# Kernel optimization log

Measured on AMD Instinct MI355X. Metric: run time of the kernel, lower is better.

Reference implementation:

```python
"""Hybrid conditioned decoder layer (1 layer) with parallel head groups.

Inputs:  x (BATCH, SEQ, D_MODEL) float32 residual stream, c (BATCH, D_MODEL) float32 conditioning.
Output:  (BATCH, SEQ, D_MODEL) float32.

Per layer (all sub-layers pre-RMSNorm, adaLN shift/scale/gate from c):
  x += 1/2 * g1 * SwiGLU_1(mod(norm(x)))                   (macaron half-step FFN)
  x += g2 * W_out [ DiffAttn_group ; RG-LRU_group ](mod(norm(x)))
  x += 1/2 * g3 * SwiGLU_2(mod(norm(x)))                   (macaron half-step FFN)
then one final RMSNorm. Both mixer groups read the output of ONE combined input
projection whose columns are partitioned among them; the group outputs are
concatenated over head groups and mixed by ONE output projection.
"""
import math
import jax, jax.numpy as jnp
from jax import lax

D_MODEL = 1024
BATCH = 4
SEQ = 8192
DEPTH = 1

D_MIX = D_MODEL
ATTN_HEADS = 4
ATTN_QK_DIM = 64
ATTN_V_DIM = 2 * ATTN_QK_DIM
ATTN_WIDTH = ATTN_HEADS * ATTN_V_DIM
ATTN_QK_WIDTH = 2 * ATTN_HEADS * ATTN_QK_DIM
RNN_WIDTH = D_MIX - ATTN_WIDTH
RNN_BLOCKS = 8
RNN_BLOCK_W = RNN_WIDTH // RNN_BLOCKS
CONV_WIDTH = 4
RG_LRU_C = 8.0
D_FF = 2816
N_BUCKETS = 32
MAX_DISTANCE = 128
Q_BLOCK = 128
NORM_EPS = 1e-6
N_MOD = 9
IN_SPLITS = (ATTN_QK_WIDTH, 2 * ATTN_QK_WIDTH, 2 * ATTN_QK_WIDTH + ATTN_WIDTH,
             2 * ATTN_QK_WIDTH + ATTN_WIDTH + RNN_WIDTH)
D_IN = 2 * ATTN_QK_WIDTH + ATTN_WIDTH + 2 * RNN_WIDTH


def rms_norm(x, g):
    xf = x.astype(jnp.float32)
    y = xf * lax.rsqrt(jnp.mean(xf * xf, axis=-1, keepdims=True) + NORM_EPS)
    return (y * g.astype(jnp.float32)).astype(x.dtype)


def modulate(h, shift, scale):
    return h * (1 + scale[:, None, :]) + shift[:, None, :]


def swiglu(h, w1, w3, w2):
    return jnp.einsum('bsf,fd->bsd', jax.nn.silu(h @ w1) * (h @ w3), w2)


def t5_bucket(rel):
    n = jnp.maximum(rel, 0)
    max_exact = N_BUCKETS // 2
    nf = jnp.maximum(n, 1).astype(jnp.float32)
    large = max_exact + (jnp.log(nf / max_exact) / math.log(MAX_DISTANCE / max_exact)
                         * (N_BUCKETS - max_exact)).astype(jnp.int32)
    large = jnp.minimum(large, N_BUCKETS - 1)
    return jnp.where(n < max_exact, n, large)


def diff_attention(q, k, v, rel_bias, lam):
    B, _, S, _ = q.shape
    scale = ATTN_QK_DIM ** -0.5
    kpos = jnp.arange(S, dtype=jnp.int32)

    def block(start):
        qb = lax.dynamic_slice_in_dim(q, start, Q_BLOCK, axis=2)
        s = jnp.einsum('bmqd,bmkd->bmqk', qb, k,
                       preferred_element_type=jnp.float32) * scale
        rel = (start + jnp.arange(Q_BLOCK, dtype=jnp.int32))[:, None] - kpos[None, :]
        bias = jnp.take(rel_bias, t5_bucket(rel), axis=0)
        s = s + jnp.transpose(bias, (2, 0, 1)).astype(jnp.float32)[None]
        s = jnp.where((rel >= 0)[None, None], s, -jnp.inf)
        p = jax.nn.softmax(s, axis=-1).reshape(B, ATTN_HEADS, 2, Q_BLOCK, S)
        a = p[:, :, 0] - lam * p[:, :, 1]
        return jnp.einsum('bhqk,bhkv->bhqv', a.astype(v.dtype), v)

    starts = jnp.arange(S // Q_BLOCK, dtype=jnp.int32) * Q_BLOCK
    o = lax.map(block, starts)
    return jnp.transpose(o, (1, 0, 3, 2, 4)).reshape(B, S, ATTN_HEADS, ATTN_V_DIM)


def causal_depthwise_conv(x, w, b):
    C = x.shape[-1]
    y = lax.conv_general_dilated(x, w[:, None, :], window_strides=(1,),
                                 padding=[(CONV_WIDTH - 1, 0)],
                                 dimension_numbers=('NWC', 'WIO', 'NWC'),
                                 feature_group_count=C)
    return y + b


def rg_lru(x, w_a, b_a, w_i, b_i, lam_L):
    B, S, C = x.shape
    xb = x.reshape(B, S, RNN_BLOCKS, RNN_BLOCK_W)
    r = jax.nn.sigmoid(jnp.einsum('bsnc,ncd->bsnd', xb, w_a).reshape(B, S, C) + b_a).astype(jnp.float32)
    i = jax.nn.sigmoid(jnp.einsum('bsnc,ncd->bsnd', xb, w_i).reshape(B, S, C) + b_i).astype(jnp.float32)
    log_a = RG_LRU_C * r * jax.nn.log_sigmoid(lam_L.astype(jnp.float32))
    a = jnp.exp(log_a)
    u = jnp.sqrt(-jnp.expm1(2.0 * log_a)) * (i * x.astype(jnp.float32))

    def combine(left, right):
        a1, b1 = left
        a2, b2 = right
        return a1 * a2, a2 * b1 + b2

    _, h = lax.associative_scan(combine, (a, u), axis=1)
    return h.astype(x.dtype)


def setup_inputs(seed: int = 0) -> dict:
    key = jax.random.key(seed)
    ks = jax.random.split(key, 32)
    f32 = jnp.float32
    nrm = lambda k, shape, s: jax.random.normal(k, shape, f32) * s
    u = jax.random.uniform(ks[21], (DEPTH, RNN_WIDTH), f32, 0.9, 0.999)
    s_a = u ** (1.0 / RG_LRU_C)
    lru_L = jnp.log(s_a) - jnp.log1p(-s_a)
    return {
        "x": nrm(ks[0], (BATCH, SEQ, D_MODEL), 1.0),
        "c": nrm(ks[1], (BATCH, D_MODEL), 1.0),
        "rel_bias": nrm(ks[2], (N_BUCKETS, 2 * ATTN_HEADS), 0.5),
        "ada_w": nrm(ks[3], (DEPTH, D_MODEL, N_MOD * D_MODEL), 0.5 * D_MODEL ** -0.5),
        "ada_b": nrm(ks[4], (DEPTH, N_MOD * D_MODEL), 0.02),
        "norm_g": 1.0 + nrm(ks[5], (DEPTH, 3, D_MODEL), 0.02),
        "ffn1_w1": nrm(ks[6], (DEPTH, D_MODEL, D_FF), D_MODEL ** -0.5),
        "ffn1_w3": nrm(ks[7], (DEPTH, D_MODEL, D_FF), D_MODEL ** -0.5),
        "ffn1_w2": nrm(ks[8], (DEPTH, D_FF, D_MODEL), D_FF ** -0.5),
        "w_in": nrm(ks[9], (DEPTH, D_MODEL, D_IN), D_MODEL ** -0.5),
        "lam_q1": nrm(ks[10], (DEPTH, ATTN_QK_DIM), 0.1),
        "lam_k1": nrm(ks[11], (DEPTH, ATTN_QK_DIM), 0.1),
        "lam_q2": nrm(ks[12], (DEPTH, ATTN_QK_DIM), 0.1),
        "lam_k2": nrm(ks[13], (DEPTH, ATTN_QK_DIM), 0.1),
        "subln_g": 1.0 + nrm(ks[14], (DEPTH, ATTN_V_DIM), 0.02),
        "conv_w": nrm(ks[15], (DEPTH, CONV_WIDTH, RNN_WIDTH), CONV_WIDTH ** -0.5),
        "conv_b": nrm(ks[16], (DEPTH, RNN_WIDTH), 0.01),
        "gate_a_w": nrm(ks[17], (DEPTH, RNN_BLOCKS, RNN_BLOCK_W, RNN_BLOCK_W), RNN_BLOCK_W ** -0.5),
        "gate_a_b": nrm(ks[18], (DEPTH, RNN_WIDTH), 0.01),
        "gate_i_w": nrm(ks[19], (DEPTH, RNN_BLOCKS, RNN_BLOCK_W, RNN_BLOCK_W), RNN_BLOCK_W ** -0.5),
        "gate_i_b": nrm(ks[20], (DEPTH, RNN_WIDTH), 0.01),
        "lru_L": lru_L,
        "w_out": nrm(ks[22], (DEPTH, D_MIX, D_MODEL), D_MIX ** -0.5),
        "ffn2_w1": nrm(ks[23], (DEPTH, D_MODEL, D_FF), D_MODEL ** -0.5),
        "ffn2_w3": nrm(ks[24], (DEPTH, D_MODEL, D_FF), D_MODEL ** -0.5),
        "ffn2_w2": nrm(ks[25], (DEPTH, D_FF, D_MODEL), D_FF ** -0.5),
        "final_g": 1.0 + nrm(ks[26], (D_MODEL,), 0.02),
    }


def reference(x, c, rel_bias, ada_w, ada_b, norm_g, ffn1_w1, ffn1_w3, ffn1_w2, w_in,
              lam_q1, lam_k1, lam_q2, lam_k2, subln_g, conv_w, conv_b,
              gate_a_w, gate_a_b, gate_i_w, gate_i_b, lru_L, w_out,
              ffn2_w1, ffn2_w3, ffn2_w2, final_g):
    B, S, _ = x.shape
    c_act = jax.nn.silu(c)
    for l in range(DEPTH):
        mod = jnp.einsum('bd,de->be', c_act, ada_w[l]) + ada_b[l]
        sh1, sc1, g1, sh2, sc2, g2, sh3, sc3, g3 = jnp.split(mod, N_MOD, axis=-1)

        h = modulate(rms_norm(x, norm_g[l, 0]), sh1, sc1)
        x = x + 0.5 * g1[:, None, :] * swiglu(h, ffn1_w1[l], ffn1_w3[l], ffn1_w2[l])

        h = modulate(rms_norm(x, norm_g[l, 1]), sh2, sc2)
        proj = h @ w_in[l]
        q, k, v, xr, gr = jnp.split(proj, IN_SPLITS, axis=-1)
        q = q.reshape(B, S, 2 * ATTN_HEADS, ATTN_QK_DIM).transpose(0, 2, 1, 3)
        k = k.reshape(B, S, 2 * ATTN_HEADS, ATTN_QK_DIM).transpose(0, 2, 1, 3)
        v = v.reshape(B, S, ATTN_HEADS, ATTN_V_DIM).transpose(0, 2, 1, 3)

        lambda_init = 0.8 - 0.6 * math.exp(-0.3 * l)
        lam = (jnp.exp(jnp.sum(lam_q1[l].astype(jnp.float32) * lam_k1[l].astype(jnp.float32)))
               - jnp.exp(jnp.sum(lam_q2[l].astype(jnp.float32) * lam_k2[l].astype(jnp.float32)))
               + lambda_init)
        o = diff_attention(q, k, v, rel_bias, lam)
        o = (rms_norm(o, subln_g[l]) * (1 - lambda_init)).reshape(B, S, ATTN_WIDTH)

        xr = causal_depthwise_conv(xr, conv_w[l], conv_b[l])
        hr = rg_lru(xr, gate_a_w[l], gate_a_b[l], gate_i_w[l], gate_i_b[l], lru_L[l])
        yr = hr * jax.nn.gelu(gr)

        mix = jnp.concatenate([o, yr], axis=-1) @ w_out[l]
        x = x + g2[:, None, :] * mix

        h = modulate(rms_norm(x, norm_g[l, 2]), sh3, sc3)
        x = x + 0.5 * g3[:, None, :] * swiglu(h, ffn2_w1[l], ffn2_w3[l], ffn2_w2[l])

    return rms_norm(x, final_g)
```

## Files before the change

### kernel.hip

```cpp
#include <hip/hip_runtime.h>
#include <cstdint>
#include <cstdio>
#include <cmath>

#ifndef MK_STAGE
#define MK_STAGE 4
#endif

constexpr int BATCH = 4, SEQ = 8192, DM = 1024, MTOK = BATCH * SEQ, DFF = 2816, DIN = 2560, NMOD = 9;
constexpr int PQ = 0, PK = 512, PV = 1024, PXR = 1536, PGR = 2048;
constexpr float LOG2E = 1.4426950408889634f;
constexpr float QSCALE = 0.125f * LOG2E;

#if MK_STAGE < 3
namespace nv {
constexpr int S = SEQ, D = DM;
typedef unsigned short bf16_t;
__device__ __forceinline__ float bf2f(bf16_t v) { return __uint_as_float(((unsigned)v) << 16); }
__device__ __forceinline__ bf16_t f2bf(float f) { unsigned u = __float_as_uint(f); return (bf16_t)((u + 0x7fffu + ((u >> 16) & 1u)) >> 16); }
__device__ __forceinline__ float sigmoidf_(float v) { return 1.f / (1.f + expf(-v)); }
__device__ __forceinline__ float gelu_tanh(float v) { const float u = 0.7978845608028654f * (v + 0.044715f * v * v * v); return 0.5f * v * (1.f + tanhf(u)); }
__device__ __forceinline__ float wave_sum(float v) {
#pragma unroll
    for (int o = 1; o < 64; o <<= 1) v += __shfl_xor(v, o);
// ... 280 lines not shown

namespace att {
typedef unsigned short bf16_t;
using bf16x8 = __attribute__((ext_vector_type(8))) short;
using s16x4 = __attribute__((ext_vector_type(4))) short;
using f32x16 = __attribute__((ext_vector_type(16))) float;
using u32x4 = __attribute__((ext_vector_type(4))) unsigned;
using f32x4v = __attribute__((ext_vector_type(4))) float;
#define ALAS __attribute__((address_space(3)))
typedef ALAS const char* lds_cptr;
typedef ALAS char* lds_ptr;
typedef short v4i16_t __attribute__((ext_vector_type(4)));
constexpr int QB = 128, KVBLK = 64, NQB = SEQ / QB;
constexpr int KSLOT = 16384, NSLOT = 3, TBLN = 384;
constexpr int L_K = 0, L_V = NSLOT * KSLOT, L_TBL = 2 * NSLOT * KSLOT, L_WSF = L_TBL + 2 * TBLN * 4, L_Q = L_WSF + 8 * 64 * 4, L_END = L_Q + 8 * 4096;
constexpr float THR = 8.f;
#define AMFMA(a, b, c) __builtin_amdgcn_mfma_f32_32x32x16_bf16(a, b, c, 0, 0, 0)
#define AWAIT_BAR(N) asm volatile("s_waitcnt vmcnt(" #N ") lgkmcnt(0)\n\ts_barrier" ::: "memory")
__device__ __forceinline__ int crow(int r, int hi) { return (r & 3) + 8 * (r >> 2) + 4 * hi; }
__device__ __forceinline__ void glds16(const void* gsrc, unsigned lds_dst) { unsigned keep;
    asm volatile("s_mov_b32 %0, m0\n\ts_mov_b32 m0, %2\n\ts_nop 0\n\tglobal_load_lds_dwordx4 %1, off\n\ts_mov_b32 m0, %0" : "=&s"(keep) : "v"(gsrc), "s"(lds_dst) : "memory"); }
__device__ __forceinline__ s16x4 vtr(lds_cptr p) { return __builtin_bit_cast(s16x4, __builtin_amdgcn_ds_read_tr16_b64_v4i16((ALAS v4i16_t*)p)); }
__device__ __forceinline__ unsigned cvtpk(float lo, float hi) { typedef float f2 __attribute__((ext_vector_type(2))); typedef __bf16 b2 __attribute__((ext_vector_type(2))); f2 v = {lo, hi}; b2 b = __builtin_convertvector(v, b2); return __builtin_bit_cast(unsigned, b); }
__device__ __forceinline__ bf16_t f2bf(float f) { unsigned u = __float_as_uint(f); return (bf16_t)((u + 0x7fffu + ((u >> 16) & 1u)) >> 16); }
__device__ __forceinline__ int t5_bucket(int n) { if (n < 16) return n; int l = 16 + (int)(logf((float)n / 16.f) / logf(8.f) * 16.f); return l < 31 ? l : 31; }
#define MX3(a, b, c) __builtin_fmaxf(__builtin_fmaxf((a), (b)), (c))
__device__ __forceinline__ float rowmax(const f32x16& p0, const f32x16& p1) {
    float a = MX3(p0[0], p0[1], p1[0]), b = MX3(p0[2], p0[3], p1[1]); a = MX3(a, p1[2], p1[3]);
#pragma unroll
    for (int r = 4; r < 16; r += 4) { a = MX3(a, p0[r], p0[r + 1]); b = MX3(b, p0[r + 2], p0[r + 3]); a = MX3(a, p1[r], p1[r + 1]); b = MX3(b, p1[r + 2], p1[r + 3]); }
    float m = __builtin_fmaxf(a, b); auto rr = __builtin_amdgcn_permlane32_swap(__float_as_uint(m), __float_as_uint(m), false, false);
    return __builtin_fmaxf(__uint_as_float(rr[0]), __uint_as_float(rr[1])); }

template <bool BAND>
__device__ __forceinline__ void tile(f32x16 (&o)[4], float& mhat, float& lreg, f32x16& negm, lds_cptr qp, lds_cptr kp, lds_cptr vp, const ALAS float* tb, ALAS float* wsf, bool first, float bfar, int r32, int hi) {
    bf16x8 kf[8], qr[4];
#pragma unroll
    for (int d0 = 0; d0 < 4; ++d0) qr[d0] = *(const ALAS bf16x8*)(qp + d0 * 1024);
#pragma unroll
    for (int d0 = 0; d0 < 4; ++d0) { kf[2 * d0] = *(const ALAS bf16x8*)(kp + d0 * 2048); kf[2 * d0 + 1] = *(const ALAS bf16x8*)(kp + d0 * 2048 + 512); }
    f32x16 C0 = AMFMA(kf[0], qr[0], negm), C1 = AMFMA(kf[1], qr[0], negm);
#pragma unroll
    for (int d0 = 1; d0 < 4; ++d0) { C0 = AMFMA(kf[2 * d0], qr[d0], C0); C1 = AMFMA(kf[2 * d0 + 1], qr[d0], C1); }
    if (BAND) {
#pragma unroll
        for (int r = 0; r < 16; ++r) { const int c = (r & 3) + 8 * (r >> 2); C0[r] += tb[-c]; C1[r] += tb[-c - 32]; }
    }
    const float rm = rowmax(C0, C1);
    if (first) {
        mhat = rm;
#pragma unroll
        for (int r = 0; r < 16; ++r) { C0[r] -= rm; C1[r] -= rm; negm[r] = bfar - mhat; }
    } else if (__any(rm > THR)) {
        const float dl = __builtin_fmaxf(rm, 0.f); mhat += dl;
#pragma unroll
        for (int r = 0; r < 16; ++r) { C0[r] -= dl; C1[r] -= dl; negm[r] = bfar - mhat; }
        const float f = __builtin_amdgcn_exp2f(-dl); lreg *= f;
        if (hi == 0) wsf[r32] = f;
#pragma unroll
        for (int r = 0; r < 16; ++r) { const float fr = wsf[crow(r, hi)];
#pragma unroll
            for (int d0 = 0; d0 < 4; ++d0) o[d0][r] *= fr; }
    }
    float sacc = 0.f;
#pragma unroll
    for (int r = 0; r < 16; ++r) { C0[r] = __builtin_amdgcn_exp2f(C0[r]); C1[r] = __builtin_amdgcn_exp2f(C1[r]); sacc += C0[r] + C1[r]; }
    lreg += sacc;
    u32x4 pw[4];
    pw[0] = (u32x4){cvtpk(C0[0], C0[1]), cvtpk(C0[2], C0[3]), cvtpk(C0[4], C0[5]), cvtpk(C0[6], C0[7])};
    pw[1] = (u32x4){cvtpk(C0[8], C0[9]), cvtpk(C0[10], C0[11]), cvtpk(C0[12], C0[13]), cvtpk(C0[14], C0[15])};
    pw[2] = (u32x4){cvtpk(C1[0], C1[1]), cvtpk(C1[2], C1[3]), cvtpk(C1[4], C1[5]), cvtpk(C1[6], C1[7])};
    pw[3] = (u32x4){cvtpk(C1[8], C1[9]), cvtpk(C1[10], C1[11]), cvtpk(C1[12], C1[13]), cvtpk(C1[14], C1[15])};
#pragma unroll
    for (int d0 = 0; d0 < 4; ++d0)
#pragma unroll
        for (int s = 0; s < 4; ++s) {
            const s16x4 lo = vtr(vp + d0 * 4096 + s * 1024), hh = vtr(vp + d0 * 4096 + s * 1024 + 512);
            const bf16x8 vf = (bf16x8){lo[0], lo[1], lo[2], lo[3], hh[0], hh[1], hh[2], hh[3]};
            o[d0] = AMFMA(__builtin_bit_cast(bf16x8, pw[s]), vf, o[d0]);
            if (s == 3) __builtin_amdgcn_sched_barrier(0);
        }
}

__device__ __forceinline__ void unit(int b, int h, int qb, const bf16_t* __restrict__ P, bf16_t* mix, const float* relb, float lam, const float* subln, char* shm) {
    int tid_ = threadIdx.x; asm volatile("" : "+v"(tid_));
    const int tid = tid_, lane = tid & 63, r32 = lane & 31, hi = lane >> 5; const int wid = __builtin_amdgcn_readfirstlane(tid >> 6), mp = wid >> 2, wq = wid & 3;
    const long rowbase = (long)b * SEQ; const int q0 = qb * QB, NT = 2 * qb + 2;
    const unsigned lds0 = (unsigned)(uintptr_t)shm; const lds_ptr shm3 = (lds_ptr)shm;
    ALAS float* tbl = (ALAS float*)(shm3 + L_TBL); ALAS float* wsf = (ALAS float*)(shm3 + L_WSF) + wid * 64;
    for (int i = tid; i < 2 * TBLN; i += 512) { const int mm = i / TBLN, rel = (i - mm * TBLN) - 128; float v = -INFINITY;
        if (rel >= 0) v = (relb[t5_bucket(rel) * 8 + 2 * h + mm] - relb[31 * 8 + 2 * h + mm]) * LOG2E;
        tbl[i] = v; }
    const float bfar = relb[31 * 8 + 2 * h + mp] * LOG2E;
    const bf16_t* Pb = P + rowbase * DIN;
    const bf16_t* ksrc = Pb + (long)lane * DIN + PK + (2 * h) * 64 + wid * 8;
    const bf16_t* vsrc = Pb + (long)(16 * (wid & 3) + (lane >> 2)) * DIN + PV + h * 128 + (wid >> 2) * 32 + (lane & 3) * 8;
    const unsigned kdst = lds0 + L_K + wid * 1024, vdst = lds0 + L_V + wid * 1024;
#define ADMA(t, slot) do { const long go_ = (long)(t) * KVBLK * DIN; \
        glds16(ksrc + go_, (unsigned)__builtin_amdgcn_readfirstlane(kdst + (slot))); glds16(ksrc + go_ + 64, (unsigned)__builtin_amdgcn_readfirstlane(kdst + (slot) + 8192)); \
        glds16(vsrc + go_, (unsigned)__builtin_amdgcn_readfirstlane(vdst + (slot))); glds16(vsrc + go_ + 64, (unsigned)__builtin_amdgcn_readfirstlane(vdst + (slot) + 8192)); } while (0)
    const lds_cptr kp0 = (lds_cptr)shm3 + L_K + mp * 8192 + hi * 1024 + r32 * 16;
    const lds_cptr vp0 = (lds_cptr)shm3 + L_V + ((lane >> 4) & 1) * 32 + (lane & 3) * 8 + (4 * hi + ((lane & 15) >> 2)) * 64;
    const lds_ptr qp0 = shm3 + L_Q + wid * 4096 + lane * 16;
    { const bf16_t* Qw = Pb + (long)(q0 + 32 * wq + r32) * DIN + PQ + (2 * h + mp) * 64 + hi * 8;
#pragma unroll
      for (int d0 = 0; d0 < 4; ++d0) *(ALAS bf16x8*)(qp0 + d0 * 1024) = *reinterpret_cast<const bf16x8*>(Qw + d0 * 16); }
    ADMA(0, 0); ADMA(1, KSLOT);
    f32x16 o[4]; o[0] = f32x16{}; o[1] = f32x16{}; o[2] = f32x16{}; o[3] = f32x16{};
    float mhat = 0.f, lreg = 0.f; f32x16 negm;
#pragma unroll
    for (int r = 0; r < 16; ++r) negm[r] = bfar;
    const int qabs = q0 + 32 * wq + r32;
    const ALAS float* tbq = tbl + mp * TBLN + (qabs + 128 - 4 * hi);
    int sl = 0, sln = 2 * KSLOT;
    const int tband = NT > 4 ? NT - 4 : 0;
    int t = 0;
// ... 61 lines not shown
using f32x16 = __attribute__((ext_vector_type(16))) float;
using f32x4 = __attribute__((ext_vector_type(4))) float;
using u32x4 = __attribute__((ext_vector_type(4))) unsigned;
typedef float f32x2g __attribute__((ext_vector_type(2)));
constexpr int TC = 64, NCH = SEQ / TC, XROW = 68, WAVE_LDS = 64 * XROW * 4;
__device__ __forceinline__ float sigm(float v) { return __builtin_amdgcn_rcpf(1.f + __expf(-v)); }
__device__ __forceinline__ float lo16(unsigned w) { return __uint_as_float(w << 16); }
__device__ __forceinline__ float hi16(unsigned w) { return __uint_as_float(w & 0xffff0000u); }
template <bool FINAL>
__device__ __forceinline__ void chunk(int b, int c, const bf16_t* __restrict__ P, const bf16_t* __restrict__ WaT, const bf16_t* __restrict__ WiT, const float* ba, const float* bi, const float* Lp,
                                      const float* cw, const float* cb, f32x2g* agg, bf16_t* mix, char* shm) {
    int tid_ = threadIdx.x; asm volatile("" : "+v"(tid_));
    const int tid = tid_, lane = tid & 63, r32 = lane & 31, hi = lane >> 5; const int n = __builtin_amdgcn_readfirstlane(tid >> 6);
    ALAS float* xcs = (ALAS float*)((att::lds_ptr)shm + n * WAVE_LDS);
    const long row0 = (long)b * SEQ + (long)c * TC; const int t0 = c * TC;
    bf16x8 afr[2][4];
#pragma unroll
    for (int tb = 0; tb < 2; ++tb) { const int tok = 32 * tb + r32;
#pragma unroll
        for (int s = 0; s < 4; ++s) { const int chl = 16 * s + 8 * hi, gch = n * 64 + chl;
            f32x4 a0 = *(const f32x4*)(cb + gch), a1 = *(const f32x4*)(cb + gch + 4);
#pragma unroll
            for (int j = 0; j < 4; ++j) {
                if (t0 + tok - 3 + j >= 0) {
                    const u32x4 raw = *(const u32x4*)(P + (row0 + tok - 3 + j) * DIN + PXR + gch);
                    const f32x4 w0 = *(const f32x4*)(cw + j * 512 + gch), w1 = *(const f32x4*)(cw + j * 512 + gch + 4);
                    a0[0] += w0[0] * lo16(raw.x); a0[1] += w0[1] * hi16(raw.x); a0[2] += w0[2] * lo16(raw.y); a0[3] += w0[3] * hi16(raw.y);
                    a1[0] += w1[0] * lo16(raw.z); a1[1] += w1[1] * hi16(raw.z); a1[2] += w1[2] * lo16(raw.w); a1[3] += w1[3] * hi16(raw.w);
                }
            }
            *(ALAS f32x4*)(xcs + tok * XROW + chl) = a0; *(ALAS f32x4*)(xcs + tok * XROW + chl + 4) = a1;
            const u32x4 pk = (u32x4){att::cvtpk(a0[0], a0[1]), att::cvtpk(a0[2], a0[3]), att::cvtpk(a1[0], a1[1]), att::cvtpk(a1[2], a1[3])};
            afr[tb][s] = __builtin_bit_cast(bf16x8, pk);
            __builtin_amdgcn_sched_barrier(0);
        } }
#pragma unroll
    for (int nb = 0; nb < 2; ++nb) {
        const int ch = n * 64 + 32 * nb + r32;
        f32x16 ra[2], ri[2]; ra[0] = f32x16{}; ra[1] = f32x16{}; ri[0] = f32x16{}; ri[1] = f32x16{};
#pragma unroll
        for (int s = 0; s < 4; ++s) {
            const bf16x8 bfa = *(const bf16x8*)(WaT + (size_t)ch * 64 + 16 * s + 8 * hi), bfi = *(const bf16x8*)(WiT + (size_t)ch * 64 + 16 * s + 8 * hi);
#pragma unroll
            for (int tb = 0; tb < 2; ++tb) { ra[tb] = __builtin_amdgcn_mfma_f32_32x32x16_bf16(afr[tb][s], bfa, ra[tb], 0, 0, 0); ri[tb] = __builtin_amdgcn_mfma_f32_32x32x16_bf16(afr[tb][s], bfi, ri[tb], 0, 0, 0); }
        }
        const float bav = ba[ch], biv = bi[ch], c8 = -8.f * log1pf(expf(-Lp[ch]));
#pragma unroll
        for (int tb = 0; tb < 2; ++tb)
#pragma unroll
            for (int r = 0; r < 16; ++r) {
                const float xv = xcs[(32 * tb + att::crow(r, hi)) * XROW + 32 * nb + r32];
                const float rr = sigm(ra[tb][r] + bav), ii = sigm(ri[tb][r] + biv), la = c8 * rr;
                ra[tb][r] = __expf(la); ri[tb][r] = sqrtf(-expm1f(2.f * la)) * (ii * xv);
                if ((r & 3) == 3) __builtin_amdgcn_sched_barrier(0);
            }
        float hc = 0.f, atot = 1.f;
        if (FINAL) { const f32x2g* ag = agg + (size_t)b * NCH * 512 + ch; int cc = 0;
            for (; cc + 8 <= c; cc += 8) { f32x2g g[8];
#pragma unroll
                for (int i = 0; i < 8; ++i) g[i] = ag[(size_t)(cc + i) * 512];
#pragma unroll
                for (int i = 0; i < 8; ++i) hc = g[i].x * hc + g[i].y; }
            for (; cc < c; ++cc) { const f32x2g g = ag[(size_t)cc * 512]; hc = g.x * hc + g.y; } }
#pragma unroll
        for (int tb = 0; tb < 2; ++tb)
#pragma unroll
            for (int g4 = 0; g4 < 4; ++g4) {
                float A0[4], A1[4], U0[4], U1[4], k0[4], k1[4];
#pragma unroll
                for (int i = 0; i < 4; ++i) {
                    auto sa = __builtin_amdgcn_permlane32_swap(__float_as_uint(ra[tb][4 * g4 + i]), __float_as_uint(ra[tb][4 * g4 + i]), false, false);
                    auto su = __builtin_amdgcn_permlane32_swap(__float_as_uint(ri[tb][4 * g4 + i]), __float_as_uint(ri[tb][4 * g4 + i]), false, false);
                    A0[i] = __uint_as_float(sa[0]); A1[i] = __uint_as_float(sa[1]); U0[i] = __uint_as_float(su[0]); U1[i] = __uint_as_float(su[1]);
                }
#pragma unroll
                for (int i = 0; i < 4; ++i) { hc = A0[i] * hc + U0[i]; k0[i] = hc; atot *= A0[i]; }
#pragma unroll
                for (int i = 0; i < 4; ++i) { hc = A1[i] * hc + U1[i]; k1[i] = hc; atot *= A1[i]; }
                if (FINAL) {
#pragma unroll
                    for (int i = 0; i < 4; ++i) xcs[(32 * tb + 8 * g4 + 4 * hi + i) * XROW + 32 * nb + r32] = hi ? k1[i] : k0[i];
                }
                __builtin_amdgcn_sched_barrier(0);
            }
        if (!FINAL) { if (hi == 0) agg[((size_t)b * NCH + c) * 512 + ch] = (f32x2g){atot, hc}; }
    }
    if (FINAL) {
        const int c8 = (lane & 7) * 8; const bf16_t* gp = P + (row0 + (lane >> 3)) * DIN + PGR + n * 64 + c8; bf16_t* mp_ = mix + (row0 + (lane >> 3)) * DM + 512 + n * 64 + c8;
        const ALAS float* hp = xcs + (lane >> 3) * XROW + c8;
#pragma unroll 1
        for (int it = 0; it < 8; ++it) {
            const u32x4 raw = *(const u32x4*)gp; const f32x4 h0 = *(const ALAS f32x4*)hp, h1 = *(const ALAS f32x4*)(hp + 4);
            const float gvv[8] = {lo16(raw.x), hi16(raw.x), lo16(raw.y), hi16(raw.y), lo16(raw.z), hi16(raw.z), lo16(raw.w), hi16(raw.w)};
            const float hv[8] = {h0[0], h0[1], h0[2], h0[3], h1[0], h1[1], h1[2], h1[3]}; float y[8];
#pragma unroll
            for (int e = 0; e < 8; ++e) { const float gv = gvv[e], uu = 0.7978845608028654f * (gv + 0.044715f * gv * gv * gv); y[e] = hv[e] * gv * sigm(2.f * uu); }
// ... 115 lines not shown
    LDS_WAIT(); asm volatile("" ::: "memory");
    const int c = lane & 7;
#pragma unroll
    for (int j = 0; j < 4; ++j) { const int n = (lane >> 3) + 8 * j; const LAS float* s = scr + (8 * c) * 33 + n;
        v4u o; o.x = pk2(s[0 * 33], s[1 * 33]); o.y = pk2(s[2 * 33], s[3 * 33]); o.z = pk2(s[4 * 33], s[5 * 33]); o.w = pk2(s[6 * 33], s[7 * 33]);
        *(GAS v4u*)(WT + (size_t)(drow0 + n) * ldt + k0 + 8 * c) = o; }
    LDS_WAIT(); asm volatile("" ::: "memory");
}
struct Args { const float* in[27]; float* out; unsigned char* ws; int ph_lo, ph_hi, li, pad; };

__device__ __forceinline__ void normmod_row(const float* xrow, const float* g, const float* sh, const float* sc, bf16* orow, int lane) {
    const GAS f32x4* xr = (const GAS f32x4*)xrow + lane;
    f32x4 v[4]; float s2 = 0.f;
#pragma unroll
    for (int j = 0; j < 4; ++j) { v[j] = xr[64 * j]; s2 += (v[j].x * v[j].x + v[j].y * v[j].y) + (v[j].z * v[j].z + v[j].w * v[j].w); }
    const float rstd = rsqrtf(wave_sum(s2) * (1.f / DM) + 1e-6f);
    GAS unsigned long long* o8 = (GAS unsigned long long*)orow + lane;
#pragma unroll
    for (int j = 0; j < 4; ++j) { const f32x4 gg = ((const f32x4*)g)[lane + 64 * j], ss = ((const f32x4*)sc)[lane + 64 * j], hh = ((const f32x4*)sh)[lane + 64 * j];
        const f32x4 y = v[j] * rstd * gg * (ss + 1.f) + hh;
        o8[64 * j] = (unsigned long long)pk2(y.x, y.y) | ((unsigned long long)pk2(y.z, y.w) << 32); }
}
__device__ __forceinline__ void finalnorm_row(float* xrow, const float* g, int lane) {
    GAS f32x4* xr = (GAS f32x4*)xrow + lane;
    f32x4 v[4]; float s2 = 0.f;
#pragma unroll
    for (int j = 0; j < 4; ++j) { v[j] = xr[64 * j]; s2 += (v[j].x * v[j].x + v[j].y * v[j].y) + (v[j].z * v[j].z + v[j].w * v[j].w); }
    const float rstd = rsqrtf(wave_sum(s2) * (1.f / DM) + 1e-6f);
#pragma unroll
    for (int j = 0; j < 4; ++j) xr[64 * j] = v[j] * rstd * ((const f32x4*)g)[lane + 64 * j];
}

constexpr int NPH = 13;
__global__ void __launch_bounds__(NWAVES * 64, 2) mk_fwd(Args args) {
    extern __shared__ __attribute__((aligned(16))) unsigned char lds[];
    LAS unsigned char* const L = (LAS unsigned char*)lds;
    volatile LAS unsigned* const MISC = (volatile LAS unsigned*)(L + MISC_OFF);
    const int tid0 = threadIdx.x, wave = __builtin_amdgcn_readfirstlane(tid0 >> 6);
#define FRESH_TID() int tid = tid0; asm volatile("" : "+v"(tid)); const int lane = tid & 63
    const int G = gridDim.x; const int bx = blockIdx.x; const int vcu = (G % 8 == 0) ? (bx % 8) * (G / 8) + bx / 8 : bx;
    unsigned char* ws = args.ws;
    gu32* ctl = (gu32*)(ws + WS_CTL);
    const float* x = args.in[0]; const float* cnd = args.in[1]; const float* rel_bias = args.in[2]; const float* ada_w = args.in[3]; const float* ada_b = args.in[4]; const float* norm_g = args.in[5];
    const float* subln_g = args.in[14]; const float* conv_w = args.in[15]; const float* conv_b = args.in[16]; const float* gab = args.in[18]; const float* gib = args.in[20]; const float* lru_L = args.in[21];
    const float* final_g = args.in[26];
    float* out = args.out;
    float* mod = (float*)(ws + WS_MOD); float* lamp = (float*)(ws + WS_LAM);
    bf16* W13A = (bf16*)(ws + WS_W13A); bf16* W2A = (bf16*)(ws + WS_W2A); bf16* W13B = (bf16*)(ws + WS_W13B); bf16* W2B = (bf16*)(ws + WS_W2B);
    bf16* WIN = (bf16*)(ws + WS_WIN); bf16* WOUT = (bf16*)(ws + WS_WOUT); bf16* WAT = (bf16*)(ws + WS_WAT); bf16* WIT = (bf16*)(ws + WS_WIT);
    bf16* H = (bf16*)(ws + WS_H); bf16* U = (bf16*)(ws + WS_U); bf16* P = (bf16*)(ws + WS_U); bf16* MIX = (bf16*)(ws + WS_MIX);
    rg::f32x2g* AGG = (rg::f32x2g*)(ws + WS_AGG);
    for (int u = tid0; u < (LDS_BYTES - LDSCTL_OFF) / 4; u += NWAVES * 64) ((LAS unsigned*)(L + LDSCTL_OFF))[u] = 0u;
    __syncthreads();
    const int lo = args.ph_lo, hi = args.ph_hi;
    const bool multi = (hi - lo) > 1;
    XcdBarrier bar; bar.bar = (unsigned*)(ctl + CW_BAR) + args.li * XCD_BAR_WORDS; bar.x = 0; bar.st = nullptr;
    if (multi) bar = xcd_barrier_post((unsigned*)(ctl + CW_BAR) + args.li * XCD_BAR_WORDS, MISC + 8);
#define IN(k) (lo <= (k) && (k) < hi)
#define SEAM(k) do { if (IN(k) && IN((k) + 1)) xcd_barrier(bar); } while (0)
    const int gw = vcu * NWAVES + wave, NGW = G * NWAVES;

    if (IN(0)) {
        FRESH_TID();
        {
            LAS float* ca = (LAS float*)(L + RING_OFF); LAS float* red = ca + BATCH * DM;
            for (int i = tid; i < BATCH * DM; i += NWAVES * 64) { const float v = cnd[i]; ca[i] = v / (1.f + __expf(-v)); }
            __syncthreads();
            for (int cbk = bx; cbk < 256; cbk += G) {
#pragma unroll 1
                for (int cc = 0; cc < 3; ++cc) {
                    const int e0 = 36 * cbk + 12 * cc; float acc[4][12];
#pragma unroll
                    for (int b = 0; b < 4; ++b)
#pragma unroll
                        for (int j = 0; j < 12; ++j) acc[b][j] = 0.f;
#pragma unroll
                    for (int i = 0; i < 2; ++i) { const int d = tid + 512 * i; const f32x4* wp = (const f32x4*)(ada_w + (size_t)d * (NMOD * DM) + e0);
                        const f32x4 w0 = wp[0], w1 = wp[1], w2 = wp[2]; const float w[12] = {w0.x, w0.y, w0.z, w0.w, w1.x, w1.y, w1.z, w1.w, w2.x, w2.y, w2.z, w2.w};
#pragma unroll
                        for (int b = 0; b < 4; ++b) { const float cv = ca[b * DM + d];
#pragma unroll
                            for (int j = 0; j < 12; ++j) acc[b][j] += cv * w[j]; } }
#pragma unroll
                    for (int b = 0; b < 4; ++b)
#pragma unroll
                        for (int j = 0; j < 12; ++j) { const float s = wave_sum(acc[b][j]); if (lane == 0) red[wave * 144 + cc * 48 + b * 12 + j] = s; }
                }
                __syncthreads();
                if (tid < 144) { const int cc = tid / 48, b = (tid % 48) / 12, j = tid % 12, e = 36 * cbk + 12 * cc + j; float s = ada_b[e];
#pragma unroll
                    for (int w = 0; w < 8; ++w) s += red[w * 144 + tid];
                    mod[(size_t)b * NMOD * DM + e] = s; }
                __syncthreads();
            }
            if (bx == 0 && wave == 0) { const float s1 = wave_sum(args.in[10][lane] * args.in[11][lane]), s2 = wave_sum(args.in[12][lane] * args.in[13][lane]); if (lane == 0) lamp[0] = expf(s1) - expf(s2) + 0.2f; }
            __syncthreads();
        }
        {
            LAS float* scr = (LAS float*)(L + RING_OFF + wave * 16384);
            constexpr int I_UP = (DM / 64) * (DFF / 32), I_DN = (DFF / 64) * (DM / 32), I_IN = (DM / 64) * (DIN / 32), I_OUT = (DM / 64) * (DM / 32), I_G = 16;
            constexpr int NITEMS = 4 * I_UP + 2 * I_DN + I_IN + I_OUT + 2 * I_G;
            for (int it = gw; it < NITEMS; it += NGW) {
                int r = it;
                if (r < 4 * I_UP) { const int which = r / I_UP; r -= which * I_UP; const int nblk = DFF / 32, kb = r / nblk, nb = r % nblk, n0 = 32 * nb;
                    const float* W = args.in[which == 0 ? 6 : which == 1 ? 7 : which == 2 ? 23 : 24]; bf16* WT = (which < 2) ? W13A : W13B;
                    transpose_tile(W, DFF, 64 * kb, n0, WT, DM, 256 * (n0 >> 7) + (n0 & 127) + ((which & 1) ? 128 : 0), scr, lane); continue; }
                r -= 4 * I_UP;
                if (r < 2 * I_DN) { const int which = r / I_DN; r -= which * I_DN; const int nblk = DM / 32, kb = r / nblk, nb = r % nblk;
                    transpose_tile(args.in[which ? 25 : 8], DM, 64 * kb, 32 * nb, which ? W2B : W2A, DFF, 32 * nb, scr, lane); continue; }
                r -= 2 * I_DN;
                if (r < I_IN) { const int nblk = DIN / 32, kb = r / nblk, nb = r % nblk; transpose_tile(args.in[9], DIN, 64 * kb, 32 * nb, WIN, DM, 32 * nb, scr, lane); continue; }
                r -= I_IN;
                if (r < I_OUT) { const int nblk = DM / 32, kb = r / nblk, nb = r % nblk; transpose_tile(args.in[22], DM, 64 * kb, 32 * nb, WOUT, DM, 32 * nb, scr, lane); continue; }
                r -= I_OUT;
                { const int which = r / I_G; r -= which * I_G; const int n = r >> 1, nb = r & 1;
                  transpose_tile(args.in[which ? 19 : 17] + n * 4096, 64, 0, 32 * nb, (which ? WIT : WAT) + n * 4096, 64, 32 * nb, scr, lane); }
            }
        }
    }
    SEAM(0);
    if (IN(1)) { FRESH_TID(); for (int m = gw; m < MTOK; m += NGW) { const float* md = mod + (size_t)(m / SEQ) * NMOD * DM; normmod_row(x + (size_t)m * DM, norm_g, md + 0 * DM, md + 1 * DM, H + (size_t)m * DM, lane); } }
    SEAM(1);
    if (IN(2)) { pg8::Gemm g{H, W13A, MTOK, 2 * DFF, DM}; pg8::StaticOrder S; S.init(MTOK, 2 * DFF, G, bx); pg8::EpiSwiglu E{U};
        pg8::gemm_phase<pg8::EpiSwiglu, pg8::StaticOrder, true, true>(L + RING_OFF, g, S, E); }
    SEAM(2);
    if (IN(3)) { pg8::Gemm g{U, W2A, MTOK, DM, DFF}; pg8::StaticOrder S; S.init(MTOK, DM, G, bx); pg8::EpiResid E{x, out, mod + 2 * DM, 0.5f};
        pg8::gemm_phase<pg8::EpiResid, pg8::StaticOrder, true, true>(L + RING_OFF, g, S, E); }
    SEAM(3);
    if (IN(4)) { FRESH_TID(); for (int m = gw; m < MTOK; m += NGW) { const float* md = mod + (size_t)(m / SEQ) * NMOD * DM; normmod_row(out + (size_t)m * DM, norm_g + DM, md + 3 * DM, md + 4 * DM, H + (size_t)m * DM, lane); } }
    SEAM(4);
    if (IN(5)) { pg8::Gemm g{H, WIN, MTOK, DIN, DM}; pg8::StaticOrder S; S.init(MTOK, DIN, G, bx); pg8::EpiProj E{P};
        pg8::gemm_phase<pg8::EpiProj, pg8::StaticOrder, true, true>(L + RING_OFF, g, S, E); }
    SEAM(5);
    if (IN(6)) {
#if MK_STAGE >= 3
        for (int i = 0; i < 2; ++i) { const int idx = (i == 0) ? bx : 511 - bx; if (bx < 256) rg::chunk<false>(idx >> 7, idx & 127, P, WAT, WIT, gab, gib, lru_L, conv_w, conv_b, AGG, MIX, (char*)lds + RING_OFF); }
        LDS_WAIT(); __syncthreads();
#endif
#if MK_STAGE >= 2
        { const float lam = lamp[0]; const int bh = (vcu >> 4) & 15, s = vcu & 15;
          if (vcu < 256) for (int i = 0; i < 4; ++i) { const int qb = (i == 0) ? 63 - s : (i == 1) ? 32 + s : (i == 2) ? 31 - s : s;
              att::unit(bh >> 2, bh & 3, qb, P, MIX, rel_bias, lam, subln_g, (char*)lds + RING_OFF); } }
#endif
    }
    SEAM(6);
    if (IN(7)) {
#if MK_STAGE >= 3
        for (int i = 0; i < 2; ++i) { const int idx = (i == 0) ? bx : 511 - bx; if (bx < 256) rg::chunk<true>(idx >> 7, idx & 127, P, WAT, WIT, gab, gib, lru_L, conv_w, conv_b, AGG, MIX, (char*)lds + RING_OFF); }
        LDS_WAIT(); __syncthreads();
#endif
    }
    SEAM(7);
    if (IN(8)) { pg8::Gemm g{MIX, WOUT, MTOK, DM, DM}; pg8::StaticOrder S; S.init(MTOK, DM, G, bx); pg8::EpiResid E{out, out, mod + 5 * DM, 1.0f};
        pg8::gemm_phase<pg8::EpiResid, pg8::StaticOrder, true, true>(L + RING_OFF, g, S, E); }
    SEAM(8);
    if (IN(9)) { FRESH_TID(); for (int m = gw; m < MTOK; m += NGW) { const float* md = mod + (size_t)(m / SEQ) * NMOD * DM; normmod_row(out + (size_t)m * DM, norm_g + 2 * DM, md + 6 * DM, md + 7 * DM, H + (size_t)m * DM, lane); } }
    SEAM(9);
    if (IN(10)) { pg8::Gemm g{H, W13B, MTOK, 2 * DFF, DM}; pg8::StaticOrder S; S.init(MTOK, 2 * DFF, G, bx); pg8::EpiSwiglu E{U};
        pg8::gemm_phase<pg8::EpiSwiglu, pg8::StaticOrder, true, true>(L + RING_OFF, g, S, E); }
    SEAM(10);
    if (IN(11)) { pg8::Gemm g{U, W2B, MTOK, DM, DFF}; pg8::StaticOrder S; S.init(MTOK, DM, G, bx); pg8::EpiResid E{out, out, mod + 8 * DM, 0.5f};
        pg8::gemm_phase<pg8::EpiResid, pg8::StaticOrder, true, true>(L + RING_OFF, g, S, E); }
    SEAM(11);
    if (IN(12)) { FRESH_TID(); for (int m = gw; m < MTOK; m += NGW) finalnorm_row(out + (size_t)m * DM, final_g, lane); }
#undef IN
#undef SEAM
}

extern "C" void kernel_launch(void* const* d_in, const int* in_sizes, int n_in, void* d_out, int out_size, void* d_ws, size_t ws_size, hipStream_t stream) {
    static int grid = 0;
    if (grid == 0) {
        if (n_in != 27 || in_sizes[0] != MTOK * DM || out_size != MTOK * DM || ws_size < WS_END) { fprintf(stderr, "kernel_launch: unexpected shapes (n_in %d, in0 %d, out %d, ws %zu); nothing launched\n", n_in, n_in > 0 ? in_sizes[0] : -1, out_size, ws_size); grid = -1; return; }
        int dev = 0, cus = 0, per_cu = 0;
        if (hipGetDevice(&dev) != hipSuccess || hipDeviceGetAttribute(&cus, hipDeviceAttributeMultiprocessorCount, dev) != hipSuccess) { grid = -1; return; }
        if (hipFuncSetAttribute((const void*)mk_fwd, hipFuncAttributeMaxDynamicSharedMemorySize, LDS_BYTES) != hipSuccess) { fprintf(stderr, "kernel_launch: hipFuncSetAttribute failed\n"); grid = -1; return; }
        if (hipOccupancyMaxActiveBlocksPerMultiprocessor(&per_cu, (const void*)mk_fwd, NWAVES * 64, LDS_BYTES) != hipSuccess || per_cu < 1) { fprintf(stderr, "kernel_launch: occupancy query says %d blocks per CU\n", per_cu); }
        (void)hipGetLastError();
        grid = cus;
        if (grid != 256) fprintf(stderr, "kernel_launch: %d CUs (built for 256)\n", grid);
    }
    if (grid < 0) return;
    (void)hipMemsetAsync((char*)d_ws + WS_CTL, 0, CTL_ZERO_BYTES, stream);
    Args a{};
    for (int i = 0; i < 27; ++i) a.in[i] = (const float*)d_in[i];
    a.out = (float*)d_out; a.ws = (unsigned char*)d_ws;
#define MK_LAUNCH(lo_, hi_, li_) do { a.ph_lo = (lo_); a.ph_hi = (hi_); a.li = (li_); hipLaunchKernelGGL(mk_fwd, dim3(grid), dim3(NWAVES * 64), LDS_BYTES, stream, a); } while (0)
#if MK_STAGE >= 4
    MK_LAUNCH(0, NPH, 0);
#elif MK_STAGE == 3
    for (int p = 0; p < NPH; ++p) MK_LAUNCH(p, p + 1, 0);
#else
    {
        using namespace nv;
        unsigned char* ws = (unsigned char*)d_ws;
        const bf16_t* P = (const bf16_t*)(ws + WS_U); bf16_t* mix = (bf16_t*)(ws + WS_MIX); const float* lam = (const float*)(ws + WS_LAM);
        float* Opart = (float*)(ws + WS_NAIVE); float* xc = (float*)(ws + WS_NAIVE); float* ub = (float*)(ws + WS_NAIVE + 64 * MiB); float* ab = (float*)(ws + WS_H);
#if MK_STAGE == 1
// ... 14 lines not shown
```

Baseline: 2.218 ms.

## Use lagged softmax rescale in attention and split RG-LRU chunk-prefix scan

The attention tile now computes exponentials against the previous running max and rescales the accumulator only when the tile's max exceeds a threshold. This takes the row-max reduction off the critical path before exp/PV. The RG-LRU chunk replaces expm1f/sqrtf with a polynomial and hardware sqrt, and splits the cross-chunk prefix scan across the two half-waves, combining them with permlane32_swap. A sched_barrier is relaxed, and macros are added to repeat phases or add extra barriers for profiling; these are off by default. The lagged-max scheme risks large bf16 P values before the rescale triggers.

```diff
diff --git a/kernel.hip b/kernel.hip
--- a/kernel.hip
+++ b/kernel.hip
@@ -336,6 +336,84 @@
     float m = __builtin_fmaxf(a, b); auto rr = __builtin_amdgcn_permlane32_swap(__float_as_uint(m), __float_as_uint(m), false, false);
     return __builtin_fmaxf(__uint_as_float(rr[0]), __uint_as_float(rr[1])); }
 
+#ifndef ATT_VAR_A
+#define ATT_VAR_A 1
+#endif
+#ifndef ATT_VAR_D
+#define ATT_VAR_D 1
+#endif
+#ifndef ATT_LAGGED
+#define ATT_LAGGED 1
+#endif
+#if ATT_LAGGED
+template <bool BAND>
+__device__ __forceinline__ void tile(f32x16 (&o)[4], float& mhat, float& lreg, f32x16& negm, lds_cptr qp, lds_cptr kp, lds_cptr vp, const ALAS float* tb, ALAS float* wsf, bool first, float bfar, int r32, int hi) {
+    bf16x8 kf[8], qr[4];
+#pragma unroll
+    for (int d0 = 0; d0 < 4; ++d0) qr[d0] = *(const ALAS bf16x8*)(qp + d0 * 1024);
+#pragma unroll
+    for (int d0 = 0; d0 < 4; ++d0) { kf[2 * d0] = *(const ALAS bf16x8*)(kp + d0 * 2048); kf[2 * d0 + 1] = *(const ALAS bf16x8*)(kp + d0 * 2048 + 512); }
+#if ATT_VAR_A
+    f32x16 C0 = AMFMA(kf[0], qr[0], negm), C1 = AMFMA(kf[1], qr[0], negm);
+#pragma unroll
+    for (int d0 = 1; d0 < 4; ++d0) { C0 = AMFMA(kf[2 * d0], qr[d0], C0); C1 = AMFMA(kf[2 * d0 + 1], qr[d0], C1); }
+#else
+    f32x16 C0 = AMFMA(kf[0], qr[0], negm);
+#pragma unroll
+    for (int d0 = 1; d0 < 4; ++d0) C0 = AMFMA(kf[2 * d0], qr[d0], C0);
+    f32x16 C1 = AMFMA(kf[1], qr[0], negm);
+#pragma unroll
+    for (int d0 = 1; d0 < 4; ++d0) C1 = AMFMA(kf[2 * d0 + 1], qr[d0], C1);
+#endif
+    if (BAND) {
+#pragma unroll
+        for (int r = 0; r < 16; ++r) { const int c = (r & 3) + 8 * (r >> 2); C0[r] += tb[-c]; C1[r] += tb[-c - 32]; }
+    }
+    if (first) {
+        const float rm = rowmax(C0, C1); mhat = rm;
+#pragma unroll
+        for (int r = 0; r < 16; ++r) { C0[r] -= rm; C1[r] -= rm; negm[r] = bfar - mhat; }
+    }
+    u32x4 pw[4]; float sacc = 0.f;
+#pragma unroll
+    for (int r = 0; r < 16; ++r) { C0[r] = __builtin_amdgcn_exp2f(C0[r]); sacc += C0[r]; }
+    pw[0] = (u32x4){cvtpk(C0[0], C0[1]), cvtpk(C0[2], C0[3]), cvtpk(C0[4], C0[5]), cvtpk(C0[6], C0[7])};
+    pw[1] = (u32x4){cvtpk(C0[8], C0[9]), cvtpk(C0[10], C0[11]), cvtpk(C0[12], C0[13]), cvtpk(C0[14], C0[15])};
+#pragma unroll
+    for (int r = 0; r < 16; ++r) { C1[r] = __builtin_amdgcn_exp2f(C1[r]); sacc += C1[r]; }
+    pw[2] = (u32x4){cvtpk(C1[0], C1[1]), cvtpk(C1[2], C1[3]), cvtpk(C1[4], C1[5]), cvtpk(C1[6], C1[7])};
+    pw[3] = (u32x4){cvtpk(C1[8], C1[9]), cvtpk(C1[10], C1[11]), cvtpk(C1[12], C1[13]), cvtpk(C1[14], C1[15])};
+    lreg += sacc;
+    const float pm = rowmax(C0, C1);
+#if ATT_VAR_D
+#pragma unroll
+    for (int d0 = 0; d0 < 4; ++d0)
+#pragma unroll
+        for (int s = 0; s < 4; ++s) {
+#else
+#pragma unroll
+    for (int s = 0; s < 4; ++s)
+#pragma unroll
+        for (int d0 = 0; d0 < 4; ++d0) {
+#endif
+            const s16x4 lo = vtr(vp + d0 * 4096 + s * 1024), hh = vtr(vp + d0 * 4096 + s * 1024 + 512);
+            const bf16x8 vf = (bf16x8){lo[0], lo[1], lo[2], lo[3], hh[0], hh[1], hh[2], hh[3]};
+            o[d0] = AMFMA(__builtin_bit_cast(bf16x8, pw[s]), vf, o[d0]);
+        }
+    if (__any(pm > 256.f)) {
+        const float dl = __builtin_fmaxf(__builtin_amdgcn_logf(pm), 0.f); mhat += dl;
+        const float f = __builtin_amdgcn_exp2f(-dl); lreg *= f;
+#pragma unroll
+        for (int r = 0; r < 16; ++r) negm[r] = bfar - mhat;
+        if (hi == 0) wsf[r32] = f;
+#pragma unroll
+        for (int r = 0; r < 16; ++r) { const float fr = wsf[crow(r, hi)];
+#pragma unroll
+            for (int d0 = 0; d0 < 4; ++d0) o[d0][r] *= fr; }
+    }
+}
+
+#else
 template <bool BAND>
 __device__ __forceinline__ void tile(f32x16 (&o)[4], float& mhat, float& lreg, f32x16& negm, lds_cptr qp, lds_cptr kp, lds_cptr vp, const ALAS float* tb, ALAS float* wsf, bool first, float bfar, int r32, int hi) {
     bf16x8 kf[8], qr[4];
@@ -386,6 +464,7 @@
         }
 }
 
+#endif
 __device__ __forceinline__ void unit(int b, int h, int qb, const bf16_t* __restrict__ P, bf16_t* mix, const float* relb, float lam, const float* subln, char* shm) {
     int tid_ = threadIdx.x; asm volatile("" : "+v"(tid_));
     const int tid = tid_, lane = tid & 63, r32 = lane & 31, hi = lane >> 5; const int wid = __builtin_amdgcn_readfirstlane(tid >> 6), mp = wid >> 2, wq = wid & 3;
@@ -513,7 +592,7 @@
             *(ALAS f32x4*)(xcs + tok * XROW + chl) = a0; *(ALAS f32x4*)(xcs + tok * XROW + chl + 4) = a1;
             const u32x4 pk = (u32x4){att::cvtpk(a0[0], a0[1]), att::cvtpk(a0[2], a0[3]), att::cvtpk(a1[0], a1[1]), att::cvtpk(a1[2], a1[3])};
             afr[tb][s] = __builtin_bit_cast(bf16x8, pk);
-            __builtin_amdgcn_sched_barrier(0);
+            if (s == 3) __builtin_amdgcn_sched_barrier(0);
         } }
 #pragma unroll
     for (int nb = 0; nb < 2; ++nb) {
@@ -532,17 +611,26 @@
             for (int r = 0; r < 16; ++r) {
                 const float xv = xcs[(32 * tb + att::crow(r, hi)) * XROW + 32 * nb + r32];
                 const float rr = sigm(ra[tb][r] + bav), ii = sigm(ri[tb][r] + biv), la = c8 * rr;
-                ra[tb][r] = __expf(la); ri[tb][r] = sqrtf(-expm1f(2.f * la)) * (ii * xv);
+                const float av = __expf(la), x2 = la + la;
+                float pl = 2.48015873e-5f; pl = pl * x2 + 1.98412698e-4f; pl = pl * x2 + 1.38888889e-3f; pl = pl * x2 + 8.33333333e-3f; pl = pl * x2 + 4.16666667e-2f;
+                pl = pl * x2 + 1.66666667e-1f; pl = pl * x2 + 0.5f; pl = pl * x2 + 1.0f;
+                const float om = (x2 > -0.5f) ? -x2 * pl : 1.f - av * av;
+                ra[tb][r] = av; ri[tb][r] = __builtin_amdgcn_sqrtf(om) * (ii * xv);
                 if ((r & 3) == 3) __builtin_amdgcn_sched_barrier(0);
             }
         float hc = 0.f, atot = 1.f;
-        if (FINAL) { const f32x2g* ag = agg + (size_t)b * NCH * 512 + ch; int cc = 0;
-            for (; cc + 8 <= c; cc += 8) { f32x2g g[8];
-#pragma unroll
-                for (int i = 0; i < 8; ++i) g[i] = ag[(size_t)(cc + i) * 512];
-#pragma unroll
-                for (int i = 0; i < 8; ++i) hc = g[i].x * hc + g[i].y; }
-            for (; cc < c; ++cc) { const f32x2g g = ag[(size_t)cc * 512]; hc = g.x * hc + g.y; } }
+        if (FINAL) {
+            const f32x2g* ag = agg + (size_t)b * NCH * 512 + ch; const int cm = c >> 1; int cc = hi ? cm : 0; const int ce = hi ? c : cm; float as = 1.f, hs = 0.f;
+            for (; cc + 16 <= ce; cc += 16) { f32x2g g[16];
+#pragma unroll
+                for (int i = 0; i < 16; ++i) g[i] = ag[(size_t)(cc + i) * 512];
+#pragma unroll
+                for (int i = 0; i < 16; ++i) { hs = g[i].x * hs + g[i].y; as *= g[i].x; } }
+            for (; cc < ce; ++cc) { const f32x2g g = ag[(size_t)cc * 512]; hs = g.x * hs + g.y; as *= g.x; }
+            auto sh_ = __builtin_amdgcn_permlane32_swap(__float_as_uint(hs), __float_as_uint(hs), false, false);
+            auto sa_ = __builtin_amdgcn_permlane32_swap(__float_as_uint(as), __float_as_uint(as), false, false);
+            hc = __uint_as_float(sa_[1]) * __uint_as_float(sh_[0]) + __uint_as_float(sh_[1]);
+        }
 #pragma unroll
         for (int tb = 0; tb < 2; ++tb)
 #pragma unroll
@@ -724,6 +812,13 @@
 }
 
 constexpr int NPH = 13;
+#ifndef MK_DUP
+#define MK_DUP -1
+#endif
+#ifndef MK_XBAR
+#define MK_XBAR 0
+#endif
+#define REPS(k) (((k) == MK_DUP) ? 2 : 1)
 __global__ void __launch_bounds__(NWAVES * 64, 2) mk_fwd(Args args) {
     extern __shared__ __attribute__((aligned(16))) unsigned char lds[];
     LAS unsigned char* const L = (LAS unsigned char*)lds;
@@ -752,7 +847,7 @@
 #define SEAM(k) do { if (IN(k) && IN((k) + 1)) xcd_barrier(bar); } while (0)
     const int gw = vcu * NWAVES + wave, NGW = G * NWAVES;
 
-    if (IN(0)) {
+    if (IN(0)) for (int rep_ = 0; rep_ < REPS(0); ++rep_) {
         FRESH_TID();
         {
             LAS float* ca = (LAS float*)(L + RING_OFF); LAS float* red = ca + BATCH * DM;
@@ -811,20 +906,20 @@
         }
     }
     SEAM(0);
-    if (IN(1)) { FRESH_TID(); for (int m = gw; m < MTOK; m += NGW) { const float* md = mod + (size_t)(m / SEQ) * NMOD * DM; normmod_row(x + (size_t)m * DM, norm_g, md + 0 * DM, md + 1 * DM, H + (size_t)m * DM, lane); } }
+    if (IN(1)) for (int rep_ = 0; rep_ < REPS(1); ++rep_) { FRESH_TID(); for (int m = gw; m < MTOK; m += NGW) { const float* md = mod + (size_t)(m / SEQ) * NMOD * DM; normmod_row(x + (size_t)m * DM, norm_g, md + 0 * DM, md + 1 * DM, H + (size_t)m * DM, lane); } }
     SEAM(1);
-    if (IN(2)) { pg8::Gemm g{H, W13A, MTOK, 2 * DFF, DM}; pg8::StaticOrder S; S.init(MTOK, 2 * DFF, G, bx); pg8::EpiSwiglu E{U};
+    if (IN(2)) for (int rep_ = 0; rep_ < REPS(2); ++rep_) { pg8::Gemm g{H, W13A, MTOK, 2 * DFF, DM}; pg8::StaticOrder S; S.init(MTOK, 2 * DFF, G, bx); pg8::EpiSwiglu E{U};
         pg8::gemm_phase<pg8::EpiSwiglu, pg8::StaticOrder, true, true>(L + RING_OFF, g, S, E); }
     SEAM(2);
-    if (IN(3)) { pg8::Gemm g{U, W2A, MTOK, DM, DFF}; pg8::StaticOrder S; S.init(MTOK, DM, G, bx); pg8::EpiResid E{x, out, mod + 2 * DM, 0.5f};
+    if (IN(3)) for (int rep_ = 0; rep_ < REPS(3); ++rep_) { pg8::Gemm g{U, W2A, MTOK, DM, DFF}; pg8::StaticOrder S; S.init(MTOK, DM, G, bx); pg8::EpiResid E{x, out, mod + 2 * DM, 0.5f};
         pg8::gemm_phase<pg8::EpiResid, pg8::StaticOrder, true, true>(L + RING_OFF, g, S, E); }
     SEAM(3);
-    if (IN(4)) { FRESH_TID(); for (int m = gw; m < MTOK; m += NGW) { const float* md = mod + (size_t)(m / SEQ) * NMOD * DM; normmod_row(out + (size_t)m * DM, norm_g + DM, md + 3 * DM, md + 4 * DM, H + (size_t)m * DM, lane); } }
+    if (IN(4)) for (int rep_ = 0; rep_ < REPS(4); ++rep_) { FRESH_TID(); for (int m = gw; m < MTOK; m += NGW) { const float* md = mod + (size_t)(m / SEQ) * NMOD * DM; normmod_row(out + (size_t)m * DM, norm_g + DM, md + 3 * DM, md + 4 * DM, H + (size_t)m * DM, lane); } }
     SEAM(4);
-    if (IN(5)) { pg8::Gemm g{H, WIN, MTOK, DIN, DM}; pg8::StaticOrder S; S.init(MTOK, DIN, G, bx); pg8::EpiProj E{P};
+    if (IN(5)) for (int rep_ = 0; rep_ < REPS(5); ++rep_) { pg8::Gemm g{H, WIN, MTOK, DIN, DM}; pg8::StaticOrder S; S.init(MTOK, DIN, G, bx); pg8::EpiProj E{P};
         pg8::gemm_phase<pg8::EpiProj, pg8::StaticOrder, true, true>(L + RING_OFF, g, S, E); }
     SEAM(5);
-    if (IN(6)) {
+    if (IN(6)) for (int rep_ = 0; rep_ < REPS(6); ++rep_) {
 #if MK_STAGE >= 3
         for (int i = 0; i < 2; ++i) { const int idx = (i == 0) ? bx : 511 - bx; if (bx < 256) rg::chunk<false>(idx >> 7, idx & 127, P, WAT, WIT, gab, gib, lru_L, conv_w, conv_b, AGG, MIX, (char*)lds + RING_OFF); }
         LDS_WAIT(); __syncthreads();
@@ -836,25 +931,26 @@
 #endif
     }
     SEAM(6);
-    if (IN(7)) {
+    if (IN(7)) for (int rep_ = 0; rep_ < REPS(7); ++rep_) {
 #if MK_STAGE >= 3
         for (int i = 0; i < 2; ++i) { const int idx = (i == 0) ? bx : 511 - bx; if (bx < 256) rg::chunk<true>(idx >> 7, idx & 127, P, WAT, WIT, gab, gib, lru_L, conv_w, conv_b, AGG, MIX, (char*)lds + RING_OFF); }
         LDS_WAIT(); __syncthreads();
 #endif
     }
     SEAM(7);
-    if (IN(8)) { pg8::Gemm g{MIX, WOUT, MTOK, DM, DM}; pg8::StaticOrder S; S.init(MTOK, DM, G, bx); pg8::EpiResid E{out, out, mod + 5 * DM, 1.0f};
+    if (IN(8)) for (int rep_ = 0; rep_ < REPS(8); ++rep_) { pg8::Gemm g{MIX, WOUT, MTOK, DM, DM}; pg8::StaticOrder S; S.init(MTOK, DM, G, bx); pg8::EpiResid E{out, out, mod + 5 * DM, 1.0f};
         pg8::gemm_phase<pg8::EpiResid, pg8::StaticOrder, true, true>(L + RING_OFF, g, S, E); }
     SEAM(8);
-    if (IN(9)) { FRESH_TID(); for (int m = gw; m < MTOK; m += NGW) { const float* md = mod + (size_t)(m / SEQ) * NMOD * DM; normmod_row(out + (size_t)m * DM, norm_g + 2 * DM, md + 6 * DM, md + 7 * DM, H + (size_t)m * DM, lane); } }
+    if (IN(9)) for (int rep_ = 0; rep_ < REPS(9); ++rep_) { FRESH_TID(); for (int m = gw; m < MTOK; m += NGW) { const float* md = mod + (size_t)(m / SEQ) * NMOD * DM; normmod_row(out + (size_t)m * DM, norm_g + 2 * DM, md + 6 * DM, md + 7 * DM, H + (size_t)m * DM, lane); } }
     SEAM(9);
-    if (IN(10)) { pg8::Gemm g{H, W13B, MTOK, 2 * DFF, DM}; pg8::StaticOrder S; S.init(MTOK, 2 * DFF, G, bx); pg8::EpiSwiglu E{U};
+    if (IN(10)) for (int rep_ = 0; rep_ < REPS(10); ++rep_) { pg8::Gemm g{H, W13B, MTOK, 2 * DFF, DM}; pg8::StaticOrder S; S.init(MTOK, 2 * DFF, G, bx); pg8::EpiSwiglu E{U};
         pg8::gemm_phase<pg8::EpiSwiglu, pg8::StaticOrder, true, true>(L + RING_OFF, g, S, E); }
     SEAM(10);
-    if (IN(11)) { pg8::Gemm g{U, W2B, MTOK, DM, DFF}; pg8::StaticOrder S; S.init(MTOK, DM, G, bx); pg8::EpiResid E{out, out, mod + 8 * DM, 0.5f};
+    if (IN(11)) for (int rep_ = 0; rep_ < REPS(11); ++rep_) { pg8::Gemm g{U, W2B, MTOK, DM, DFF}; pg8::StaticOrder S; S.init(MTOK, DM, G, bx); pg8::EpiResid E{out, out, mod + 8 * DM, 0.5f};
         pg8::gemm_phase<pg8::EpiResid, pg8::StaticOrder, true, true>(L + RING_OFF, g, S, E); }
     SEAM(11);
-    if (IN(12)) { FRESH_TID(); for (int m = gw; m < MTOK; m += NGW) finalnorm_row(out + (size_t)m * DM, final_g, lane); }
+    if (IN(12)) for (int rep_ = 0; rep_ < REPS(12); ++rep_) { FRESH_TID(); for (int m = gw; m < MTOK; m += NGW) finalnorm_row(out + (size_t)m * DM, final_g, lane); }
+    for (int xb_ = 0; xb_ < MK_XBAR; ++xb_) xcd_barrier(bar);
 #undef IN
 #undef SEAM
 }
```

Result: faster. 2.124 ms (-4.2%).
